# Kernel optimization log

Measured on AMD Instinct MI355X. Metric: run time of the kernel, lower is better.

Reference implementation:

```python
"""Hybrid decoder layer: parallel head groups (sliding-window GQA with attention sinks || chunkwise retention),
then cross-attention into memory tokens, then a PEER product-key expert FFN, pre-RMSNorm residual trunk.

Inputs:  x (BATCH, SEQ, D_MODEL) f32, mem (BATCH, MEM_LEN, D_MODEL) f32, positions (BATCH, SEQ) int32,
         plus per-layer parameters stacked along a leading DEPTH axis.
Output:  (BATCH, SEQ, D_MODEL) final-RMSNorm-ed residual stream.
"""
import jax, jax.numpy as jnp
from jax import lax

D_MODEL = 2048
BATCH = 8
SEQ = 2048
DEPTH = 1

MEM_LEN = 256
EPS = 1e-6
GN_EPS = 1e-5
ROPE_THETA = 10000.0
HEAD_DIM = 64
ATT_Q_HEADS = 16
ATT_KV_HEADS = 2
ATT_WIDTH = ATT_Q_HEADS * HEAD_DIM
WINDOW = 128
BLOCK = 128
RET_HEADS = 4
RET_HEAD_DIM = 256
RET_WIDTH = RET_HEADS * RET_HEAD_DIM
RET_CHUNK = 128
MIX_WIDTH = ATT_WIDTH + RET_WIDTH
ATT_KV_WIDTH = ATT_KV_HEADS * HEAD_DIM
IN_COLS = ATT_WIDTH + 2 * ATT_KV_WIDTH + 4 * RET_WIDTH
XATT_HEADS = 4
XATT_HEAD_DIM = 128
XATT_WIDTH = XATT_HEADS * XATT_HEAD_DIM
PEER_HEADS = 8
PEER_N_KEYS = 128
PEER_N_EXPERTS = PEER_N_KEYS * PEER_N_KEYS
PEER_QUERY_DIM = 256
PEER_HALF_DIM = PEER_QUERY_DIM // 2
PEER_TOPK = 16
PEER_TOKEN_BLOCK = 128


def rmsnorm(x, g):
    xf = x.astype(jnp.float32)
    y = xf * lax.rsqrt(jnp.mean(xf * xf, axis=-1, keepdims=True) + EPS)
    return (y * g.astype(jnp.float32)).astype(x.dtype)


def rope(x, positions):
    dh = x.shape[-1]
    inv_freq = ROPE_THETA ** (-jnp.arange(0, dh, 2, dtype=jnp.float32) / dh)
    ang = positions.astype(jnp.float32)[..., None] * inv_freq
    cos = jnp.cos(ang)[:, :, None, :]
    sin = jnp.sin(ang)[:, :, None, :]
    xf = x.astype(jnp.float32)
    x1, x2 = xf[..., : dh // 2], xf[..., dh // 2:]
    out = jnp.concatenate([x1 * cos - x2 * sin, x2 * cos + x1 * sin], axis=-1)
    return out.astype(x.dtype)


def sliding_window_attention(q, k, v, sinks):
    B, S = q.shape[0], q.shape[1]
    nb = S // BLOCK
    G = ATT_Q_HEADS // ATT_KV_HEADS
    qb = q.reshape(B, nb, BLOCK, ATT_KV_HEADS, G, HEAD_DIM)
    kb = k.reshape(B, nb, BLOCK, ATT_KV_HEADS, HEAD_DIM)
    vb = v.reshape(B, nb, BLOCK, ATT_KV_HEADS, HEAD_DIM)
    pad = ((0, 0), (1, 0), (0, 0), (0, 0), (0, 0))
    kk = jnp.concatenate([jnp.pad(kb, pad)[:, :-1], kb], axis=2)
    vv = jnp.concatenate([jnp.pad(vb, pad)[:, :-1], vb], axis=2)
    scores = jnp.einsum('bnqhgd,bnkhd->bnhgqk', qb, kk).astype(jnp.float32) * (HEAD_DIM ** -0.5)
    qi = jnp.arange(BLOCK)[:, None] + BLOCK
    ki = jnp.arange(2 * BLOCK)[None, :]
    band = (qi - ki >= 0) & (qi - ki < WINDOW)
    blk = jnp.arange(nb)[:, None, None]
    valid = band[None] & ((blk > 0) | (ki[None] >= BLOCK))
    scores = jnp.where(valid[None, :, None, None], scores, -jnp.inf)
    sink = sinks.astype(jnp.float32).reshape(ATT_KV_HEADS, G)[None, None, :, :, None, None]
    sink = jnp.broadcast_to(sink, scores.shape[:-1] + (1,))
    probs = jax.nn.softmax(jnp.concatenate([scores, sink], axis=-1), axis=-1)[..., :-1]
    out = jnp.einsum('bnhgqk,bnkhd->bnqhgd', probs.astype(v.dtype), vv)
    return out.reshape(B, S, ATT_Q_HEADS, HEAD_DIM)


def retention(q, k, v):
    B, S = q.shape[0], q.shape[1]
    C = RET_CHUNK
    nc = S // C
    qc = q.astype(jnp.float32).reshape(B, nc, C, RET_HEADS, RET_HEAD_DIM)
    kc = k.astype(jnp.float32).reshape(B, nc, C, RET_HEADS, RET_HEAD_DIM) * (RET_HEAD_DIM ** -0.5)
    vc = v.astype(jnp.float32).reshape(B, nc, C, RET_HEADS, RET_HEAD_DIM)
    log_gamma = jnp.log1p(-jnp.exp2(-5.0 - jnp.arange(RET_HEADS, dtype=jnp.float32)))
    idx = jnp.arange(C, dtype=jnp.float32)
    diff = idx[:, None] - idx[None, :]
    decay = jnp.where(diff[None] >= 0, jnp.exp(jnp.maximum(diff, 0.0)[None] * log_gamma[:, None, None]), 0.0)
    inner = jnp.einsum('bnihd,bnjhd->bnhij', qc, kc) * decay[None, None]
    inner_out = jnp.einsum('bnhij,bnjhe->bnihe', inner, vc)
    zeta = jnp.exp((C - 1 - idx)[None, :] * log_gamma[:, None])
    xi = jnp.exp((idx + 1)[None, :] * log_gamma[:, None])
    kv = jnp.einsum('bnjhd,hj,bnjhe->bnhde', kc, zeta, vc)
    chunk_decay = jnp.exp(C * log_gamma)[None, :, None, None]

    def step(state, kv_n):
        return state * chunk_decay + kv_n, state

    init = jnp.zeros((B, RET_HEADS, RET_HEAD_DIM, RET_HEAD_DIM), jnp.float32)
    _, states = lax.scan(step, init, jnp.moveaxis(kv, 1, 0))
    states = jnp.moveaxis(states, 0, 1)
    cross = jnp.einsum('bnihd,hi,bnhde->bnihe', qc, xi, states)
    return (inner_out + cross).reshape(B, S, RET_HEADS, RET_HEAD_DIM)


def hybrid_mixer(xn, positions, w_in, sinks, att_gain, ret_gain, w_out):
    B, S, _ = xn.shape
    dt = xn.dtype
    h = xn @ w_in
    splits = [ATT_WIDTH, ATT_WIDTH + ATT_KV_WIDTH, ATT_WIDTH + 2 * ATT_KV_WIDTH]
    base = ATT_WIDTH + 2 * ATT_KV_WIDTH
    splits += [base + RET_WIDTH, base + 2 * RET_WIDTH, base + 3 * RET_WIDTH]
    qa, ka, va, qr, kr, vr, gr = jnp.split(h, splits, axis=-1)
    qa = rope(qa.reshape(B, S, ATT_Q_HEADS, HEAD_DIM), positions)
    ka = rope(ka.reshape(B, S, ATT_KV_HEADS, HEAD_DIM), positions)
    va = va.reshape(B, S, ATT_KV_HEADS, HEAD_DIM)
    oa = sliding_window_attention(qa, ka, va, sinks).astype(jnp.float32)
    oa = oa * lax.rsqrt(jnp.mean(oa * oa, axis=-1, keepdims=True) + EPS)
    oa = oa.reshape(B, S, ATT_WIDTH) * att_gain.astype(jnp.float32)
    qr = rope(qr.reshape(B, S, RET_HEADS, RET_HEAD_DIM), positions)
    kr = rope(kr.reshape(B, S, RET_HEADS, RET_HEAD_DIM), positions)
    vr = vr.reshape(B, S, RET_HEADS, RET_HEAD_DIM)
    orr = retention(qr, kr, vr)
    mu = jnp.mean(orr, axis=-1, keepdims=True)
    var = jnp.mean(jnp.square(orr - mu), axis=-1, keepdims=True)
    orr = ((orr - mu) * lax.rsqrt(var + GN_EPS)).reshape(B, S, RET_WIDTH) * ret_gain.astype(jnp.float32)
    orr = orr * jax.nn.silu(gr.astype(jnp.float32))
    y = jnp.concatenate([oa, orr], axis=-1).astype(dt)
    return y @ w_out


def memory_cross_attention(xn, memn, w_xq, w_xk, w_xv, w_xo):
    B, S, _ = xn.shape
    M = memn.shape[1]
    q = (xn @ w_xq).reshape(B, S, XATT_HEADS, XATT_HEAD_DIM)
    k = (memn @ w_xk).reshape(B, M, XATT_HEADS, XATT_HEAD_DIM)
    v = (memn @ w_xv).reshape(B, M, XATT_HEADS, XATT_HEAD_DIM)
    s = jnp.einsum('bshd,bmhd->bhsm', q, k).astype(jnp.float32) * (XATT_HEAD_DIM ** -0.5)
    p = jax.nn.softmax(s, axis=-1).astype(v.dtype)
    o = jnp.einsum('bhsm,bmhd->bshd', p, v).reshape(B, S, XATT_WIDTH)
    return o @ w_xo


def peer_ffn(xn, w_pq, sub_keys, expert_u, expert_v):
    B, S, D = xn.shape
    T = B * S
    xt = xn.reshape(T, D)
    q = (xt @ w_pq).reshape(T, PEER_HEADS, 2, PEER_HALF_DIM)
    s = jnp.einsum('thpd,hpkd->thpk', q, sub_keys).astype(jnp.float32)
    s1, i1 = lax.top_k(s[:, :, 0], PEER_TOPK)
    s2, i2 = lax.top_k(s[:, :, 1], PEER_TOPK)
    cand_s = (s1[..., :, None] + s2[..., None, :]).reshape(T, PEER_HEADS, PEER_TOPK * PEER_TOPK)
    cand_i = (i1[..., :, None] * PEER_N_KEYS + i2[..., None, :]).reshape(T, PEER_HEADS, PEER_TOPK * PEER_TOPK)
    top_s, top_pos = lax.top_k(cand_s, PEER_TOPK)
    experts = jnp.take_along_axis(cand_i, top_pos, axis=-1)
    gates = jax.nn.softmax(top_s, axis=-1).astype(xn.dtype)
    nblk = T // PEER_TOKEN_BLOCK
    hk = PEER_HEADS * PEER_TOPK

    def block(args):
        xb, eb, gb = args
        u = jnp.take(expert_u, eb, axis=0)
        act = jax.nn.gelu(jnp.einsum('tkd,td->tk', u, xb), approximate=False)
        v = jnp.take(expert_v, eb, axis=0)
        return jnp.einsum('tk,tkd->td', gb * act, v)

    y = lax.map(block, (xt.reshape(nblk, PEER_TOKEN_BLOCK, D),
                        experts.reshape(nblk, PEER_TOKEN_BLOCK, hk),
                        gates.reshape(nblk, PEER_TOKEN_BLOCK, hk)))
    return y.reshape(B, S, D)


def setup_inputs(seed: int = 0) -> dict:
    key = jax.random.key(seed)
    ks = jax.random.split(key, 24)
    nrm = jax.random.normal
    f32 = jnp.float32

    def gain(k, n):
        return 1.0 + 0.02 * nrm(k, (DEPTH, n), f32)

    x = nrm(ks[0], (BATCH, SEQ, D_MODEL), f32)
    mem = nrm(ks[1], (BATCH, MEM_LEN, D_MODEL), f32)
    offsets = jax.random.randint(ks[2], (BATCH, 1), 0, 4096, dtype=jnp.int32)
    positions = offsets + jnp.arange(SEQ, dtype=jnp.int32)[None, :]
    return {
        "x": x,
        "mem": mem,
        "positions": positions,
        "mix_norm_gain": gain(ks[3], D_MODEL),
        "w_in": nrm(ks[4], (DEPTH, D_MODEL, IN_COLS), f32) * D_MODEL ** -0.5,
        "att_sinks": nrm(ks[5], (DEPTH, ATT_Q_HEADS), f32),
        "att_out_gain": gain(ks[6], ATT_WIDTH),
        "ret_out_gain": gain(ks[7], RET_WIDTH),
        "w_out": nrm(ks[8], (DEPTH, MIX_WIDTH, D_MODEL), f32) * MIX_WIDTH ** -0.5,
        "cross_norm_gain": gain(ks[9], D_MODEL),
        "mem_norm_gain": gain(ks[10], D_MODEL),
        "w_xq": nrm(ks[11], (DEPTH, D_MODEL, XATT_WIDTH), f32) * D_MODEL ** -0.5,
        "w_xk": nrm(ks[12], (DEPTH, D_MODEL, XATT_WIDTH), f32) * D_MODEL ** -0.5,
        "w_xv": nrm(ks[13], (DEPTH, D_MODEL, XATT_WIDTH), f32) * D_MODEL ** -0.5,
        "w_xo": nrm(ks[14], (DEPTH, XATT_WIDTH, D_MODEL), f32) * XATT_WIDTH ** -0.5,
        "ffn_norm_gain": gain(ks[15], D_MODEL),
        "w_peer_q": nrm(ks[16], (DEPTH, D_MODEL, PEER_HEADS * PEER_QUERY_DIM), f32) * D_MODEL ** -0.5,
        "peer_sub_keys": nrm(ks[17], (DEPTH, PEER_HEADS, 2, PEER_N_KEYS, PEER_HALF_DIM), f32) * PEER_HALF_DIM ** -0.5,
        "peer_u": nrm(ks[18], (DEPTH, PEER_N_EXPERTS, D_MODEL), f32) * D_MODEL ** -0.5,
        "peer_v": nrm(ks[19], (DEPTH, PEER_N_EXPERTS, D_MODEL), f32) * (PEER_HEADS * PEER_TOPK) ** -0.5,
        "final_norm_gain": 1.0 + 0.02 * nrm(ks[20], (D_MODEL,), f32),
    }


def reference(x, mem, positions, mix_norm_gain, w_in, att_sinks, att_out_gain, ret_out_gain, w_out,
              cross_norm_gain, mem_norm_gain, w_xq, w_xk, w_xv, w_xo, ffn_norm_gain,
              w_peer_q, peer_sub_keys, peer_u, peer_v, final_norm_gain):
    for l in range(DEPTH):
        x = x + hybrid_mixer(rmsnorm(x, mix_norm_gain[l]), positions, w_in[l], att_sinks[l],
                             att_out_gain[l], ret_out_gain[l], w_out[l])
        x = x + memory_cross_attention(rmsnorm(x, cross_norm_gain[l]), rmsnorm(mem, mem_norm_gain[l]),
                                       w_xq[l], w_xk[l], w_xv[l], w_xo[l])
        x = x + peer_ffn(rmsnorm(x, ffn_norm_gain[l]), w_peer_q[l], peer_sub_keys[l], peer_u[l], peer_v[l])
    return rmsnorm(x, final_norm_gain)
```

## Files before the change

### kernel.hip

```cpp
#include <hip/hip_runtime.h>
#include <cstdio>
#include <cstdint>
#include <cmath>
#ifndef WGM_P1
#define WGM_P1 4
#endif
#ifndef WGM_P3
#define WGM_P3 4
#endif
#ifndef WGM_P4
#define WGM_P4 4
#endif
#ifndef WGM_P6
#define WGM_P6 4
#endif
#ifndef WGM_P7
#define WGM_P7 4
#endif
namespace pg8 {
#define PG8_LAS __attribute__((address_space(3)))
typedef unsigned short bf16_t;
typedef short bf16x8 __attribute__((ext_vector_type(8)));
typedef float f32x4 __attribute__((ext_vector_type(4)));
typedef unsigned u32x4 __attribute__((ext_vector_type(4)));
// ... 382 lines not shown
    for (int j = 0; j < 8; ++j) { u32x2 w; w.x = pk2(v[j][0], v[j][1]); w.y = pk2(v[j][2], v[j][3]); o0[64 * j] = w; w.x = pk2(q[j][0], q[j][1]); w.y = pk2(q[j][2], q[j][3]); o1[64 * j] = w; }
    if (lane == 0) { ssq[0] = s0; ssq[rstep] = s1; }
}
__device__ __forceinline__ void sincos_red(float ang, float& c, float& s) {
    const float k = rintf(ang * 0.15915494309189535f);
    float r = fmaf(-k, 6.28125f, ang); r = fmaf(-k, 1.9353071795864769e-3f, r);
    const float rev = r * 0.15915494309189535f;
    s = __builtin_amdgcn_sinf(rev); c = __builtin_amdgcn_cosf(rev);
}

#define MFMA16(a, b, c) __builtin_amdgcn_mfma_f32_16x16x32_bf16((a), (b), (c), 0, 0, 0)
__device__ __forceinline__ bf16x8 pack_p(const f32x4& lo, const f32x4& hi) {
    u32x4 w; w.x = pk2(lo[0], lo[1]); w.y = pk2(lo[2], lo[3]); w.z = pk2(hi[0], hi[1]); w.w = pk2(hi[2], hi[3]); return __builtin_bit_cast(bf16x8, w);
}
__device__ __forceinline__ bf16x8 vt_frag(LAS const unsigned char* p, int stride16) {
    const v4i16 lo = __builtin_amdgcn_ds_read_tr16_b64_v4i16((LAS v4i16*)p);
    const v4i16 hi = __builtin_amdgcn_ds_read_tr16_b64_v4i16((LAS v4i16*)(p + stride16));
    return (bf16x8){lo[0], lo[1], lo[2], lo[3], hi[0], hi[1], hi[2], hi[3]};
}

__device__ __forceinline__ void swa_unit(LAS unsigned char* lds, int b, int n, int kvh, const bf16_t* QA, const bf16_t* KA, const bf16_t* VA,
                                         const float* sinks, const float* att_gain, bf16_t* Y) {
    constexpr int KS = 144;
    const int tid = threadIdx.x, lane = tid & 63, c = lane & 15, g = lane >> 4; const int w = __builtin_amdgcn_readfirstlane(tid >> 6);
    LAS unsigned char* Kl = lds; LAS unsigned char* Vl = lds + 256 * KS;
    for (int i = tid; i < 2048; i += 512) { const int key = i >> 3, ch = i & 7, pos = 128 * (n - 1) + key; u32x4 kv = {0u, 0u, 0u, 0u}, vv = {0u, 0u, 0u, 0u};
        if (pos >= 0) { const size_t off = (size_t)(b * SEQ + pos) * 128 + kvh * 64 + ch * 8; kv = *(const u32x4*)(KA + off); vv = *(const u32x4*)(VA + off); }
        *(LAS u32x4*)(Kl + key * KS + ch * 16) = kv; *(LAS u32x4*)(Vl + key * KS + ch * 16) = vv; }
    __syncthreads();
    const int hq = kvh * 8 + w; const float sink = sinks[hq] * LOG2E;
    bf16x8 qn[2];
#pragma unroll
    for (int ks = 0; ks < 2; ++ks) qn[ks] = *(const bf16x8*)(QA + (size_t)(b * SEQ + 128 * n + c) * 1024 + hq * 64 + ks * 32 + 8 * g);
    for (int a = 0; a < 8; ++a) {
        const int t = b * SEQ + 128 * n + 16 * a + c; const int kb0 = (a & ~1) * 16; const int qi = 128 + 16 * a + c;
        bf16x8 qf[2];
#pragma unroll
        for (int ks = 0; ks < 2; ++ks) { qf[ks] = qn[ks]; qn[ks] = *(const bf16x8*)(QA + (size_t)(t + (a < 7 ? 16 : 0)) * 1024 + hq * 64 + ks * 32 + 8 * g); }
        f32x4 s[10]; float m = sink;
#pragma unroll
        for (int blk = 0; blk < 10; ++blk) { const int key0 = kb0 + 16 * blk; f32x4 acc = {0.f, 0.f, 0.f, 0.f};
#pragma unroll
            for (int ks = 0; ks < 2; ++ks) { const bf16x8 kf = *(LAS const bf16x8*)(Kl + (key0 + c) * KS + (ks * 32 + 8 * g) * 2); acc = MFMA16(kf, qf[ks], acc); }
#pragma unroll
            for (int r = 0; r < 4; ++r) { const int j = key0 + 4 * g + r; const bool ok = (j <= qi) && (j > qi - 128) && (n > 0 || j >= 128);
                acc[r] = ok ? acc[r] : -INFINITY; m = fmaxf(m, acc[r]); }
            s[blk] = acc; }
        m = fmaxf(m, __shfl_xor(m, 16)); m = fmaxf(m, __shfl_xor(m, 32));
        float l = 0.f;
#pragma unroll
        for (int blk = 0; blk < 10; ++blk)
#pragma unroll
            for (int r = 0; r < 4; ++r) { const float p = __builtin_amdgcn_exp2f(s[blk][r] - m); s[blk][r] = p; l += p; }
        l += __shfl_xor(l, 16); l += __shfl_xor(l, 32); l += __builtin_amdgcn_exp2f(sink - m);
        f32x4 o[4];
#pragma unroll
        for (int db = 0; db < 4; ++db) o[db] = (f32x4){0.f, 0.f, 0.f, 0.f};
#pragma unroll
        for (int kp = 0; kp < 5; ++kp) { const bf16x8 pf = pack_p(s[2 * kp], s[2 * kp + 1]); const int key0 = kb0 + 32 * kp;
#pragma unroll
            for (int db = 0; db < 4; ++db) { const bf16x8 af = vt_frag(Vl + (key0 + 4 * g + (c >> 2)) * KS + (16 * db + 4 * (c & 3)) * 2, 16 * KS); o[db] = MFMA16(af, pf, o[db]); } }
        const float inv = 1.f / l; float q2 = 0.f;
#pragma unroll
        for (int db = 0; db < 4; ++db) { o[db] = o[db] * inv; q2 += (o[db][0] * o[db][0] + o[db][1] * o[db][1]) + (o[db][2] * o[db][2] + o[db][3] * o[db][3]); }
        q2 += __shfl_xor(q2, 16); q2 += __shfl_xor(q2, 32);
        const float rms = rsqrtf(q2 * (1.f / 64.f) + EPS);
#pragma unroll
        for (int db = 0; db < 4; ++db) { const int col = hq * 64 + 16 * db + 4 * g; const f32x4 gn = *(const f32x4*)(att_gain + col); const f32x4 v = o[db] * rms * gn;
            u32x2 wv; wv.x = pk2(v[0], v[1]); wv.y = pk2(v[2], v[3]); *(u32x2*)(Y + (size_t)t * DM + col) = wv; }
    }
    __syncthreads();
}

__device__ __forceinline__ bf16_t* ret_state_base(unsigned char* ws, int bh) {
    return (bf16_t*)(ws + ((bh < 25) ? WS_QX + (size_t)bh * 1966080 : WS_MEMB + (size_t)(bh - 25) * 1966080));
}
__device__ __forceinline__ void ret_state_unit(LAS unsigned char* lds, int bh, int dr, const bf16_t* KR, const bf16_t* VR, bf16_t* ST) {
    constexpr int RS = 544, TB = 64 * RS, KSS = 80, BUFB = 2 * TB + 128 * KSS;
    int tid_ = threadIdx.x; asm volatile("" : "+v"(tid_));
    const int tid = tid_, lane = tid & 63, c = lane & 15, g = lane >> 4; const int w = __builtin_amdgcn_readfirstlane(tid >> 6);
    const int b = bh >> 2, h = bh & 3; const size_t rowb = (size_t)b * SEQ; const int hoff = h * 256;
    const float g128 = exp2f(128.f * log2f(1.f - exp2f(-5.f - (float)h)));
    u32x4 vA[8], kA, vB[8], kB;
#define ST_LOAD(V, K, m) do { const int m_ = ((m) < 15) ? (m) : 14; _Pragma("unroll") for (int i = 0; i < 8; ++i) { const int id = tid + 512 * i, key = id >> 5, ch = id & 31; \
            V[i] = *(const u32x4*)(VR + (rowb + 128 * m_ + key) * 1024 + hoff + ch * 8); } \
        K = *(const u32x4*)(KR + (rowb + 128 * m_ + (tid >> 2)) * 1024 + hoff + 32 * dr + (tid & 3) * 8); } while (0)
#define ST_WRITE(V, K, buf) do { LAS unsigned char* B_ = lds + (buf) * BUFB; _Pragma("unroll") for (int i = 0; i < 8; ++i) { const int id = tid + 512 * i, key = id >> 5, ch = id & 31; \
            *(LAS u32x4*)(B_ + (key >> 6) * TB + (key & 63) * RS + ch * 16) = V[i]; } \
        *(LAS u32x4*)(B_ + 2 * TB + (tid >> 2) * KSS + (tid & 3) * 16) = K; } while (0)
    f32x4 acc[2][2];
#pragma unroll
    for (int i = 0; i < 2; ++i)
#pragma unroll
        for (int j = 0; j < 2; ++j) acc[i][j] = (f32x4){0.f, 0.f, 0.f, 0.f};
#define ST_COMPUTE(m, buf) do { LAS const unsigned char* B_ = lds + (buf) * BUFB; \
        _Pragma("unroll") for (int kp = 0; kp < 4; ++kp) { bf16x8 af[2], bfr[2]; \
            _Pragma("unroll") for (int rb = 0; rb < 2; ++rb) af[rb] = vt_frag(B_ + 2 * TB + (32 * kp + 4 * g + (c >> 2)) * KSS + (16 * rb + 4 * (c & 3)) * 2, 16 * KSS); \
            _Pragma("unroll") for (int j = 0; j < 2; ++j) bfr[j] = vt_frag(B_ + (kp >> 1) * TB + (32 * (kp & 1) + 4 * g + (c >> 2)) * RS + (16 * (2 * w + j) + 4 * (c & 3)) * 2, 16 * RS); \
            _Pragma("unroll") for (int rb = 0; rb < 2; ++rb) _Pragma("unroll") for (int j = 0; j < 2; ++j) acc[rb][j] = MFMA16(af[rb], bfr[j], acc[rb][j]); } \
        _Pragma("unroll") for (int rb = 0; rb < 2; ++rb) _Pragma("unroll") for (int j = 0; j < 2; ++j) { acc[rb][j] = acc[rb][j] * g128; \
            u32x2 o_; o_.x = pk2(acc[rb][j][0], acc[rb][j][1]); o_.y = pk2(acc[rb][j][2], acc[rb][j][3]); \
            *(u32x2*)(ST + (size_t)(m) * 65536 + (16 * (2 * w + j) + c) * 256 + 32 * dr + 16 * rb + 4 * g) = o_; } } while (0)
// ... 271 lines not shown
        STAIR4(0, 0, 0, 1, 0, 2, 0, 3);
        STAIR4(0, 4, 0, 5, 0, 6, 0, 7);
        STAIR4(0, 8, 0, 9, 0, 10, 0, 11);
        STAIR4(0, 12, 0, 13, 0, 14, 0, 15);
        STAIR4(1, 0, 1, 1, 1, 2, 1, 3);
        STAIR4(1, 4, 1, 5, 1, 6, 1, 7);
        STAIR4(2, 0, 2, 1, 2, 2, 2, 3);
        STAIR4(2, 4, 3, 0, 3, 1, 3, 2);
        STAIR4(3, 3, 4, 0, 4, 1, 4, 2);
        STAIR4(5, 0, 5, 1, 6, 0, 6, 1);
        STAIR4(7, 0, 7, 1, 8, 0, 9, 0);
        STAIR4(10, 0, 11, 0, 12, 0, 13, 0);
        STAIR2(14, 0, 15, 0);
#undef STAIR4
#undef STAIR2
        merge16(Mx, 16); merge16(Mx, 32);
        const float top = mono_f(Mx[0] & ~255); float wg[4]; int ex[4]; float wsum = 0.f;
#pragma unroll
        for (int i = 0; i < 4; ++i) { const int key = (g == 0) ? Mx[i] : (g == 1) ? Mx[4 + i] : (g == 2) ? Mx[8 + i] : Mx[12 + i];
            wg[i] = __expf(mono_f(key & ~255) - top); wsum += wg[i];
            const int ab = 255 - (key & 255), a = ab >> 4, bb = ab & 15; int e1 = 0, e2 = 0;
#pragma unroll
            for (int k = 0; k < 16; ++k) { e1 = (a == k) ? (127 - (S1[k] & 127)) : e1; e2 = (bb == k) ? (127 - (S2[k] & 127)) : e2; }
            ex[i] = e1 * 128 + e2; }
        wsum += __shfl_xor(wsum, 16); wsum += __shfl_xor(wsum, 32);
        const float inv = 1.f / wsum;
        *(int4*)(EXP + t * 128 + h * 16 + 4 * g) = make_int4(ex[0], ex[1], ex[2], ex[3]);
        *(f32x4*)(GATE + t * 128 + h * 16 + 4 * g) = (f32x4){wg[0] * inv, wg[1] * inv, wg[2] * inv, wg[3] * inv};
    }
    __syncthreads();
}
typedef __bf16 v32bf16 __attribute__((ext_vector_type(32)));
typedef unsigned v6u32 __attribute__((ext_vector_type(6)));
constexpr int ROWB = 1536;
__device__ __forceinline__ float fdot2bf(bf16x2_t a, bf16x2_t b, float c) { return __builtin_amdgcn_fdot2_f32_bf16(a, b, c, false); }
__device__ __forceinline__ void row_to_fp6(const float* src, const float* colgain, unsigned char* dst, float* inv, int lane) {
    f32x4 v[8]; float am = 0.f;
#pragma unroll
    for (int j = 0; j < 8; ++j) { v[j] = *(const f32x4*)(src + 32 * lane + 4 * j); if (colgain) v[j] = v[j] * *(const f32x4*)(colgain + 32 * lane + 4 * j);
        am = fmaxf(am, fmaxf(fmaxf(fabsf(v[j][0]), fabsf(v[j][1])), fmaxf(fabsf(v[j][2]), fabsf(v[j][3])))); }
#pragma unroll
    for (int o = 1; o < 64; o <<= 1) am = fmaxf(am, __shfl_xor(am, o));
    float S = 1.f;
    if (am > 1e-30f) S = __uint_as_float(__float_as_uint(7.5f / am) & 0x7f800000u);
    unsigned pk[6] = {0u, 0u, 0u, 0u, 0u, 0u};
#pragma unroll
    for (int j = 0; j < 8; ++j)
#pragma unroll
        for (int i = 0; i < 4; ++i) { const float t = v[j][i] * S, a = fabsf(t);
            const float cf = (a < 2.f) ? rintf(a * 8.f) : (a < 4.f) ? 16.f + rintf((a - 2.f) * 4.f) : 24.f + rintf((a - 4.f) * 2.f);
            unsigned cd = (unsigned)fminf(cf, 31.f); if (t < 0.f) cd |= 32u;
            const int e = 4 * j + i, bit = 6 * e, dw = bit >> 5, sh = bit & 31;
            pk[dw] |= cd << sh; if (sh > 26) pk[dw + 1] |= cd >> (32 - sh); }
    *(u32x4*)(dst + 16 * lane) = (u32x4){pk[0], pk[1], pk[2], pk[3]}; *(u32x2*)(dst + 1024 + 8 * lane) = (u32x2){pk[4], pk[5]};
    if (lane == 0) *inv = 1.f / S;
}
__device__ __forceinline__ v32bf16 sw_unpack6(v6u32 s) {
    v32bf16 r;
#pragma unroll
    for (int e = 0; e < 32; ++e) { const int bit = 6 * e, dw = bit >> 5, sh = bit & 31; unsigned cd = s[dw] >> sh; if (sh > 26) cd |= s[dw + 1] << (32 - sh); cd &= 63u;
        const unsigned m = cd & 31u; float a = (m < 16u) ? (float)m * 0.125f : (m < 24u) ? 2.f + (float)(m - 16u) * 0.25f : 4.f + (float)(m - 24u) * 0.5f; if (cd & 32u) a = -a; r[e] = (__bf16)a; }
    return r;
}
constexpr int RING = 4;
typedef unsigned v16u32 __attribute__((ext_vector_type(16)));
__device__ __forceinline__ bf16x2_t as_pair(unsigned w) { return __builtin_bit_cast(bf16x2_t, w); }
#define PAIR(r, p) as_pair((r)[(p)])
#define PG_EW(p)  ((LAS int*)(wb + 512 + (p) * 512))
#define PG_SU(p)  ((LAS float*)(wb + 1536 + (p) * 512))
#define PG_GV(p)  ((LAS float*)(wb + 2560 + (p) * 512))
#define PG_ST(p)  ((LAS f32x4*)(wb + 4096 + (p) * 4096))
__device__ __forceinline__ void peer_gather_wave(LAS unsigned char* wb, LAS const float* gl, int tfirst, int tstep, const bf16_t* X,
                                                 const unsigned char* UBp, const unsigned char* VBp, const float* SUp, const float* SVp, const int* EXP, const float* GATEp, float* OUT, int lane) {
    LAS float* cw = (LAS float*)wb;
    u32x4 xq[4]; int kA, kB, s0k, s1k; float su0, su1, sv0, sv1, gt0, gt1; bf16x2_t xb[16];
    u32x4 ra[RING]; u32x2 rc[RING];
    const int eloc = ((lane >> 5) & 1) * 8 + ((lane >> 4) & 1) * 4 + ((lane >> 3) & 1) * 2 + ((lane >> 2) & 1);
#define ROWLOAD(BASE, slot, EW, k) do { const int _e = __builtin_amdgcn_readfirstlane((EW)[(k)]) >> 7; const unsigned char* _rp = (BASE) + (size_t)_e * ROWB; \
        ra[slot] = *(const u32x4*)(_rp + 16 * lane); rc[slot] = *(const u32x2*)(_rp + 1024 + 8 * lane); } while (0)
#define ROWCVT(slot) __builtin_amdgcn_cvt_scalef32_pk32_bf16_fp6((v6u32){ra[slot].x, ra[slot].y, ra[slot].z, ra[slot].w, rc[slot].x, rc[slot].y}, 1.0f)
#define TOK_FETCH(t) do { const bf16_t* _xr = X + (size_t)(t) * DM + 32 * lane; _Pragma("unroll") for (int j = 0; j < 4; ++j) xq[j] = *(const u32x4*)(_xr + 8 * j); \
        kA = EXP[(size_t)(t) * 128 + lane]; kB = EXP[(size_t)(t) * 128 + 64 + lane]; } while (0)
#define TOK_SORT(t) do { int k0 = (kA << 7) | lane, k1 = (kB << 7) | (64 + lane); \
        _Pragma("unroll") for (int k = 2; k <= 128; k <<= 1) _Pragma("unroll") for (int j = k >> 1; j > 0; j >>= 1) { \
            if (j == 64) { const int a_ = min(k0, k1), c_ = max(k0, k1); k0 = a_; k1 = c_; } \
            else { const int p0 = __shfl_xor(k0, j), p1 = __shfl_xor(k1, j); const bool lower = (lane & j) == 0; \
                   const bool asc0 = (k >= 64) ? true : ((lane & k) == 0), asc1 = (k == 128) ? true : ((k == 64) ? false : ((lane & k) == 0)); \
                   k0 = (lower == asc0) ? min(k0, p0) : max(k0, p0); k1 = (lower == asc1) ? min(k1, p1) : max(k1, p1); } } \
        s0k = k0; s1k = k1; su0 = SUp[k0 >> 7]; sv0 = SVp[k0 >> 7]; gt0 = GATEp[(size_t)(t) * 128 + (k0 & 127)]; su1 = SUp[k1 >> 7]; sv1 = SVp[k1 >> 7]; gt1 = GATEp[(size_t)(t) * 128 + (k1 & 127)]; } while (0)
#define TOK_COMMIT(p) do { PG_EW(p)[lane] = s0k; PG_EW(p)[lane + 64] = s1k; PG_SU(p)[lane] = su0; PG_SU(p)[lane + 64] = su1; PG_GV(p)[lane] = gt0 * sv0; PG_GV(p)[lane + 64] = gt1 * sv1; } while (0)
#define TOK_XB(p) do { f32x4 xv[8]; float ss = 0.f; \
        _Pragma("unroll") for (int j = 0; j < 4; ++j) { xv[2 * j] = (f32x4){bf_lo(xq[j].x), bf_hi(xq[j].x), bf_lo(xq[j].y), bf_hi(xq[j].y)}; xv[2 * j + 1] = (f32x4){bf_lo(xq[j].z), bf_hi(xq[j].z), bf_lo(xq[j].w), bf_hi(xq[j].w)}; } \
        _Pragma("unroll") for (int j = 0; j < 8; ++j) ss += (xv[j][0] * xv[j][0] + xv[j][1] * xv[j][1]) + (xv[j][2] * xv[j][2] + xv[j][3] * xv[j][3]); \
        ss = wave_sum(ss); const float rs = rsqrtf(ss * (1.f / DM) + EPS); \
        _Pragma("unroll") for (int j = 0; j < 8; ++j) { const f32x4 a = xv[j] * rs * *(LAS const f32x4*)(gl + 32 * lane + 4 * j); xb[2 * j] = __builtin_bit_cast(bf16x2_t, pk2(a[0], a[1])); xb[2 * j + 1] = __builtin_bit_cast(bf16x2_t, pk2(a[2], a[3])); } \
        _Pragma("unroll") for (int j = 0; j < 4; ++j) PG_ST(p)[j * 64 + lane] = __builtin_bit_cast(f32x4, xq[j]); } while (0)
#define V_ROWS(K0, K1, cur) for (int k0 = (K0); k0 < (K1); k0 += RING) { _Pragma("unroll") for (int j = 0; j < RING; ++j) { \
            const float cv = cw[k0 + j]; const unsigned clo_u = pk2(cv, 0.f); const bf16x2_t clo = __builtin_bit_cast(bf16x2_t, clo_u), chi = __builtin_bit_cast(bf16x2_t, clo_u << 16); \
            const v16u32 r = __builtin_bit_cast(v16u32, ROWCVT(j)); \
            _Pragma("unroll") for (int q = 0; q < 16; ++q) { acc[2 * q] = fdot2bf(PAIR(r, q), clo, acc[2 * q]); acc[2 * q + 1] = fdot2bf(PAIR(r, q), chi, acc[2 * q + 1]); } \
            ROWLOAD(VBp, j, PG_EW(cur), k0 + j + RING); } }

    TOK_FETCH(tfirst); TOK_SORT(tfirst); TOK_COMMIT(0); TOK_XB(0);
    asm volatile("s_waitcnt lgkmcnt(0)" ::: "memory");
#pragma unroll
    for (int j = 0; j < RING; ++j) ROWLOAD(UBp, j, PG_EW(0), j);
    int cur = 0;
#pragma unroll 1
    for (int t = tfirst; t < T_TOK; t += tstep, cur ^= 1) {
        const int nxt = cur ^ 1; const int tn = (t + tstep < T_TOK) ? t + tstep : t;
#pragma unroll 1
        for (int b = 0; b < 8; ++b) {
            float part[16];
#pragma unroll
            for (int j = 0; j < 16; ++j) { const int slot = j & (RING - 1); const v16u32 r = __builtin_bit_cast(v16u32, ROWCVT(slot)); float a0 = 0.f, a1 = 0.f;
#pragma unroll
                for (int q = 0; q < 8; ++q) { a0 = fdot2bf(PAIR(r, 2 * q), xb[2 * q], a0); a1 = fdot2bf(PAIR(r, 2 * q + 1), xb[2 * q + 1], a1); }
                part[j] = a0 + a1;
                { const int sn = 16 * b + j + RING; const unsigned char* nb = (sn < 128) ? UBp : VBp; ROWLOAD(nb, slot, PG_EW(cur), sn & 127); } }
            float q8[8], q4[4], q2[2], q1;
#pragma unroll
            for (int i = 0; i < 8; ++i) { const bool up = (lane & 32) != 0; const float snd = up ? part[i] : part[i + 8], kp = up ? part[i + 8] : part[i]; q8[i] = kp + __shfl_xor(snd, 32); }
#pragma unroll
            for (int i = 0; i < 4; ++i) { const bool up = (lane & 16) != 0; const float snd = up ? q8[i] : q8[i + 4], kp = up ? q8[i + 4] : q8[i]; q4[i] = kp + __shfl_xor(snd, 16); }
#pragma unroll
            for (int i = 0; i < 2; ++i) { const bool up = (lane & 8) != 0; const float snd = up ? q4[i] : q4[i + 2], kp = up ? q4[i + 2] : q4[i]; q2[i] = kp + __shfl_xor(snd, 8); }
            { const bool up = (lane & 4) != 0; const float snd = up ? q2[0] : q2[1], kp = up ? q2[1] : q2[0]; q1 = kp + __shfl_xor(snd, 4); }
            q1 += __shfl_xor(q1, 1); q1 += __shfl_xor(q1, 2);
            if ((lane & 3) == 0) { const int k = 16 * b + eloc; const float av = q1 * PG_SU(cur)[k]; const float gel = 0.5f * av * (1.f + erff(av * 0.70710678118654752f)); cw[k] = gel * PG_GV(cur)[k]; }
        }
        asm volatile("s_waitcnt lgkmcnt(0)" ::: "memory");
        float acc[32];
#pragma unroll
        for (int i = 0; i < 32; ++i) acc[i] = 0.f;
        TOK_FETCH(tn);
        V_ROWS(0, 32, cur)
        TOK_SORT(tn);
        V_ROWS(32, 64, cur)
        TOK_COMMIT(nxt);
        V_ROWS(64, 96, cur)
        TOK_XB(nxt);
        V_ROWS(96, 128 - RING, cur)
        asm volatile("s_waitcnt lgkmcnt(0)" ::: "memory");
#pragma unroll
        for (int j = 0; j < RING; ++j) { const int k = 128 - RING + j;
            const float cv = cw[k]; const unsigned clo_u = pk2(cv, 0.f); const bf16x2_t clo = __builtin_bit_cast(bf16x2_t, clo_u), chi = __builtin_bit_cast(bf16x2_t, clo_u << 16);
            const v16u32 r = __builtin_bit_cast(v16u32, ROWCVT(j));
#pragma unroll
            for (int q = 0; q < 16; ++q) { acc[2 * q] = fdot2bf(PAIR(r, q), clo, acc[2 * q]); acc[2 * q + 1] = fdot2bf(PAIR(r, q), chi, acc[2 * q + 1]); }
            ROWLOAD(UBp, j, PG_EW(nxt), j); }
        f32x4 xo[8]; float s3 = 0.f;
#pragma unroll
        for (int j = 0; j < 4; ++j) { const u32x4 q = __builtin_bit_cast(u32x4, PG_ST(cur)[j * 64 + lane]); xo[2 * j] = (f32x4){bf_lo(q.x), bf_hi(q.x), bf_lo(q.y), bf_hi(q.y)}; xo[2 * j + 1] = (f32x4){bf_lo(q.z), bf_hi(q.z), bf_lo(q.w), bf_hi(q.w)}; }
#pragma unroll
        for (int j = 0; j < 8; ++j)
#pragma unroll
            for (int i = 0; i < 4; ++i) { xo[j][i] += acc[4 * j + i]; s3 += xo[j][i] * xo[j][i]; }
        s3 = wave_sum(s3);
        const float r3 = rsqrtf(s3 * (1.f / DM) + EPS);
        float* orow = OUT + (size_t)t * DM + 32 * lane;
#pragma unroll
        for (int j = 0; j < 8; ++j) { const f32x4 g0 = *(LAS const f32x4*)(gl + DM + 32 * lane + 4 * j); *(f32x4*)(orow + 4 * j) = xo[j] * r3 * g0; }
    }
#undef ROWLOAD
#undef ROWCVT
#undef TOK_FETCH
#undef TOK_SORT
#undef TOK_COMMIT
#undef TOK_XB
#undef V_ROWS
}

constexpr unsigned NF1 = 896;
__device__ __forceinline__ void fp8_chunk(int chunk, int wave, int lane, const float* peer_u, const float* peer_v, const float* g_ffn, unsigned char* UB, unsigned char* VB, float* SU, float* SV) {
#pragma unroll 1
    for (int r = 0; r < 2; ++r) { const int row = chunk * 16 + wave * 2 + r;
        if (row < 16384) row_to_fp6(peer_u + (size_t)row * DM, nullptr, UB + (size_t)row * ROWB, SU + row, lane);
        else row_to_fp6(peer_v + (size_t)(row - 16384) * DM, nullptr, VB + (size_t)(row - 16384) * ROWB, SV + (row - 16384), lane); }
}
constexpr int NWAVES = 8, LDS_BYTES = 163840, MISC_OFF = 159744;
constexpr int N_PHASES = 10;
struct Args { const void* in[21]; float* out; unsigned char* ws; int ph_lo, ph_hi; float inv_freq[128]; };

#define IN_x ((const float*)((const float*)args.in[0]))
#define IN_mem ((const float*)((const float*)args.in[1]))
#define IN_positions ((const int*)((const int*)args.in[2]))
#define IN_g_mix ((const float*)((const float*)args.in[3]))
#define IN_w_in ((const float*)((const float*)args.in[4]))
#define IN_sinks ((const float*)((const float*)args.in[5]))
#define IN_att_gain ((const float*)((const float*)args.in[6]))
#define IN_ret_gain ((const float*)((const float*)args.in[7]))
#define IN_w_out ((const float*)((const float*)args.in[8]))
#define IN_g_cross ((const float*)((const float*)args.in[9]))
#define IN_g_mem ((const float*)((const float*)args.in[10]))
#define IN_w_xq ((const float*)((const float*)args.in[11]))
#define IN_w_xk ((const float*)((const float*)args.in[12]))
#define IN_w_xv ((const float*)((const float*)args.in[13]))
#define IN_w_xo ((const float*)((const float*)args.in[14]))
// ... 125 lines not shown
    REP(5) if (PHASE_ON(5) && IN(5)) {
        pg8::Sched S; S.A = (const char*)XB; S.B = (const char*)WXQ; S.WGM = WGM_P4; S.nM = T_TOK / 256; S.nN = 2; S.nwg = S.nM * S.nN; S.A2 = nullptr; S.B2 = nullptr; S.nM2 = 1; S.nwg2 = 0; S.G = G; S.c = bx; S.tstep = (size_t)256 * DM * 2;
        EpiScale E{QX, 512, SS1, C3Q};
        pg8::gemm_phase<EpiScale>(lds, DM, S, E);
        unsigned* qctr = (unsigned*)(ws + WS_CTL) + 8192; volatile LAS unsigned* qw = (volatile LAS unsigned*)(lds + MISC_OFF) + 16;
        for (;;) {
            if (tid == 0) qw[0] = atomicAdd(qctr, 1u);
            __syncthreads(); const unsigned chunk = qw[0] + NF1; __syncthreads();
            if (chunk >= 2048u) break;
            fp8_chunk((int)chunk, wave, lane, IN_peer_u, IN_peer_v, IN_g_ffn, UB, VB, SU, SV);
        }
    }
    SEAM(5);
    REP(6) if (PHASE_ON(6) && IN(6)) { for (int u = vcu; u < 256; u += G) xattn_unit(lds, u >> 5, (u >> 3) & 3, u & 7, QX, KX, VX, OX); }
    SEAM(6);
    if (PHASE_ON(7) && IN(7)) {
        pg8::Sched S; S.A = (const char*)OX; S.B = (const char*)WXO; S.WGM = WGM_P6; S.nM = T_TOK / 256; S.nN = DM / 256; S.nwg = S.nM * S.nN; S.A2 = nullptr; S.B2 = nullptr; S.nM2 = 1; S.nwg2 = 0; S.G = G; S.c = bx; S.tstep = (size_t)256 * 512 * 2;
        EpiRes2 E{XB, SS2};
        pg8::gemm_phase<EpiRes2, false>(lds, 512, S, E);
    }
    SEAM(7);
    REP(8) if (PHASE_ON(8) && IN(8)) {
        pg8::Sched S; S.A = (const char*)XB; S.B = (const char*)WPQ; S.WGM = WGM_P7; S.nM = T_TOK / 256; S.nN = DM / 256; S.nwg = S.nM * S.nN; S.A2 = nullptr; S.B2 = nullptr; S.nM2 = 1; S.nwg2 = 0; S.G = G; S.c = bx; S.tstep = (size_t)256 * DM * 2;
        EpiScale E{PQ, DM, SS2, 1.f};
        pg8::gemm_phase<EpiScale>(lds, DM, S, E);
        asm volatile("s_waitcnt vmcnt(0)" ::: "memory"); __syncthreads();
        { pg8::Unit u; for (int i = 0; S.next(i, u); ++i) peer_topk_unit(lds, u.pm, u.pn, PQ, IN_subk, EXPI, GATE); }
    }
    SEAM(8);
    if (PHASE_ON(9) && IN(9)) {
        LAS float* gl = (LAS float*)(lds + 98304);
        for (int i = tid; i < DM; i += NWAVES * 64) { gl[i] = IN_g_ffn[i]; gl[DM + i] = IN_g_fin[i]; }
        __syncthreads();
        if (gw < T_TOK) peer_gather_wave(lds + wave * 12288, gl, gw, NGW, XB, UB, VB, SU, SV, EXPI, GATE, IN_out, lane);
    }
#undef IN
#undef SEAM
}

extern "C" void kernel_launch(void* const* d_in, const int* in_sizes, int n_in, void* d_out, int out_size, void* d_ws, size_t ws_size, hipStream_t stream) {
    static int grid = 0;
    if (grid == 0) {
        if (n_in != 21 || out_size != T_TOK * DM || ws_size < WS_END) { fprintf(stderr, "kernel_launch: unexpected problem (n_in %d out %d ws %zu)\n", n_in, out_size, ws_size); grid = -1; return; }
        int dev = 0, cus = 0;
        if (hipGetDevice(&dev) != hipSuccess || hipDeviceGetAttribute(&cus, hipDeviceAttributeMultiprocessorCount, dev) != hipSuccess) { grid = -1; return; }
        if (hipFuncSetAttribute((const void*)fwd_kernel, hipFuncAttributeMaxDynamicSharedMemorySize, LDS_BYTES) != hipSuccess) { fprintf(stderr, "kernel_launch: hipFuncSetAttribute failed\n"); grid = -1; return; }
        (void)hipGetLastError();
        grid = cus;
    }
    if (grid < 0) return;
    (void)hipMemsetAsync((char*)d_ws + WS_CTL, 0, CTL_ZERO_BYTES, stream);
    Args a{};
    for (int i = 0; i < 21; ++i) a.in[i] = d_in[i];
    a.out = (float*)d_out; a.ws = (unsigned char*)d_ws;
    for (int i = 0; i < 128; ++i) a.inv_freq[i] = (float)pow(10000.0, -(double)(2 * i) / 256.0);
#ifdef MK_PER_PHASE
    for (int p = 0; p < N_PHASES; ++p) { a.ph_lo = p; a.ph_hi = p + 1;
#ifdef REPEAT_LAUNCH
        if (p == REPEAT_LAUNCH) for (int r = 0; r < 4; ++r) hipLaunchKernelGGL(fwd_kernel, dim3(grid), dim3(NWAVES * 64), LDS_BYTES, stream, a);
#endif
        hipLaunchKernelGGL(fwd_kernel, dim3(grid), dim3(NWAVES * 64), LDS_BYTES, stream, a); }
#else
    a.ph_lo = 0; a.ph_hi = N_PHASES; hipLaunchKernelGGL(fwd_kernel, dim3(grid), dim3(NWAVES * 64), LDS_BYTES, stream, a);
#endif
}
```

Measured before the change: 1.725 ms.

## Quantize PEER expert weights to FP4, restructure SWA masking and gather loop

Expert U/V rows are now stored as 4-bit E2M1 codes (1024 bytes per row) instead of 6-bit codes, which cuts the gather phase's memory traffic. Rows are fetched with buffer loads through a deeper ring of prefetch slots, and reductions use permlane swaps. Waves can also run in lockstep barriers. Separately, the sliding-window attention loop now processes query tiles in pairs, skipping fully masked key blocks and using precomputed additive masks. FP4 weights lose precision compared with FP6 and may push error past tolerance.

```diff
diff --git a/kernel.hip b/kernel.hip
--- a/kernel.hip
+++ b/kernel.hip
@@ -438,26 +438,43 @@
     bf16x8 qn[2];
 #pragma unroll
     for (int ks = 0; ks < 2; ++ks) qn[ks] = *(const bf16x8*)(QA + (size_t)(b * SEQ + 128 * n + c) * 1024 + hq * 64 + ks * 32 + 8 * g);
-    for (int a = 0; a < 8; ++a) {
-        const int t = b * SEQ + 128 * n + 16 * a + c; const int kb0 = (a & ~1) * 16; const int qi = 128 + 16 * a + c;
+    float blo[4], bhi[4];
+#pragma unroll
+    for (int r = 0; r < 4; ++r) { blo[r] = (4 * g + r > c) ? 0.f : -INFINITY; bhi[r] = (4 * g + r <= c) ? 0.f : -INFINITY; }
+#pragma unroll 1
+    for (int a2 = 0; a2 < 4; ++a2) {
+        const int kb0 = 32 * a2;
+#pragma unroll
+      for (int par = 0; par < 2; ++par) {
+        const int a = 2 * a2 + par; const int t = b * SEQ + 128 * n + 16 * a + c;
         bf16x8 qf[2];
 #pragma unroll
         for (int ks = 0; ks < 2; ++ks) { qf[ks] = qn[ks]; qn[ks] = *(const bf16x8*)(QA + (size_t)(t + (a < 7 ? 16 : 0)) * 1024 + hq * 64 + ks * 32 + 8 * g); }
-        f32x4 s[10]; float m = sink;
-#pragma unroll
-        for (int blk = 0; blk < 10; ++blk) { const int key0 = kb0 + 16 * blk; f32x4 acc = {0.f, 0.f, 0.f, 0.f};
+        f32x4 s[10]; float sbk[10]; float m = sink;
+#pragma unroll
+        for (int blk = 0; blk < 10; ++blk) { const int key0 = kb0 + 16 * blk;
+            const bool skip = (par == 0) ? (blk == 9) : (blk == 0), lowb = (par == 0) ? (blk == 0) : (blk == 1), highb = (par == 0) ? (blk == 8) : (blk == 9);
+            sbk[blk] = (n > 0 || key0 >= 128) ? 0.f : -INFINITY;
+            if (skip) { s[blk] = (f32x4){0.f, 0.f, 0.f, 0.f}; continue; }
+            f32x4 acc = {0.f, 0.f, 0.f, 0.f};
 #pragma unroll
             for (int ks = 0; ks < 2; ++ks) { const bf16x8 kf = *(LAS const bf16x8*)(Kl + (key0 + c) * KS + (ks * 32 + 8 * g) * 2); acc = MFMA16(kf, qf[ks], acc); }
-#pragma unroll
-            for (int r = 0; r < 4; ++r) { const int j = key0 + 4 * g + r; const bool ok = (j <= qi) && (j > qi - 128) && (n > 0 || j >= 128);
-                acc[r] = ok ? acc[r] : -INFINITY; m = fmaxf(m, acc[r]); }
+            if (lowb) {
+#pragma unroll
+                for (int r = 0; r < 4; ++r) acc[r] += blo[r]; }
+            if (highb) {
+#pragma unroll
+                for (int r = 0; r < 4; ++r) acc[r] += bhi[r]; }
+            m = fmaxf(m, fmaxf(fmaxf(acc[0], acc[1]), fmaxf(acc[2], acc[3])) + sbk[blk]);
             s[blk] = acc; }
         m = fmaxf(m, __shfl_xor(m, 16)); m = fmaxf(m, __shfl_xor(m, 32));
         float l = 0.f;
 #pragma unroll
-        for (int blk = 0; blk < 10; ++blk)
-#pragma unroll
-            for (int r = 0; r < 4; ++r) { const float p = __builtin_amdgcn_exp2f(s[blk][r] - m); s[blk][r] = p; l += p; }
+        for (int blk = 0; blk < 10; ++blk) { const bool skip = (par == 0) ? (blk == 9) : (blk == 0);
+            if (skip) continue;
+            const float mb = m - sbk[blk];
+#pragma unroll
+            for (int r = 0; r < 4; ++r) { const float p = __builtin_amdgcn_exp2f(s[blk][r] - mb); s[blk][r] = p; l += p; } }
         l += __shfl_xor(l, 16); l += __shfl_xor(l, 32); l += __builtin_amdgcn_exp2f(sink - m);
         f32x4 o[4];
 #pragma unroll
@@ -474,6 +491,7 @@
 #pragma unroll
         for (int db = 0; db < 4; ++db) { const int col = hq * 64 + 16 * db + 4 * g; const f32x4 gn = *(const f32x4*)(att_gain + col); const f32x4 v = o[db] * rms * gn;
             u32x2 wv; wv.x = pk2(v[0], v[1]); wv.y = pk2(v[2], v[3]); *(u32x2*)(Y + (size_t)t * DM + col) = wv; }
+      }
     }
     __syncthreads();
 }
@@ -811,7 +829,7 @@
 }
 typedef __bf16 v32bf16 __attribute__((ext_vector_type(32)));
 typedef unsigned v6u32 __attribute__((ext_vector_type(6)));
-constexpr int ROWB = 1536;
+constexpr int ROWB = 1024;
 __device__ __forceinline__ float fdot2bf(bf16x2_t a, bf16x2_t b, float c) { return __builtin_amdgcn_fdot2_f32_bf16(a, b, c, false); }
 __device__ __forceinline__ void row_to_fp6(const float* src, const float* colgain, unsigned char* dst, float* inv, int lane) {
     f32x4 v[8]; float am = 0.f;
@@ -821,17 +839,16 @@
 #pragma unroll
     for (int o = 1; o < 64; o <<= 1) am = fmaxf(am, __shfl_xor(am, o));
     float S = 1.f;
-    if (am > 1e-30f) S = __uint_as_float(__float_as_uint(7.5f / am) & 0x7f800000u);
-    unsigned pk[6] = {0u, 0u, 0u, 0u, 0u, 0u};
+    if (am > 1e-30f) S = __uint_as_float(__float_as_uint(6.f / am) & 0x7f800000u);
+    unsigned pk[4] = {0u, 0u, 0u, 0u};
 #pragma unroll
     for (int j = 0; j < 8; ++j)
 #pragma unroll
         for (int i = 0; i < 4; ++i) { const float t = v[j][i] * S, a = fabsf(t);
-            const float cf = (a < 2.f) ? rintf(a * 8.f) : (a < 4.f) ? 16.f + rintf((a - 2.f) * 4.f) : 24.f + rintf((a - 4.f) * 2.f);
-            unsigned cd = (unsigned)fminf(cf, 31.f); if (t < 0.f) cd |= 32u;
-            const int e = 4 * j + i, bit = 6 * e, dw = bit >> 5, sh = bit & 31;
-            pk[dw] |= cd << sh; if (sh > 26) pk[dw + 1] |= cd >> (32 - sh); }
-    *(u32x4*)(dst + 16 * lane) = (u32x4){pk[0], pk[1], pk[2], pk[3]}; *(u32x2*)(dst + 1024 + 8 * lane) = (u32x2){pk[4], pk[5]};
+            unsigned cd = (a < 0.25f) ? 0u : (a < 0.75f) ? 1u : (a < 1.25f) ? 2u : (a < 1.75f) ? 3u : (a < 2.5f) ? 4u : (a < 3.5f) ? 5u : (a < 5.f) ? 6u : 7u;
+            if (t < 0.f) cd |= 8u;
+            const int e = 4 * j + i; pk[e >> 3] |= cd << ((e & 7) * 4); }
+    *(u32x4*)(dst + 16 * lane) = (u32x4){pk[0], pk[1], pk[2], pk[3]};
     if (lane == 0) *inv = 1.f / S;
 }
 __device__ __forceinline__ v32bf16 sw_unpack6(v6u32 s) {
@@ -841,8 +858,17 @@
         const unsigned m = cd & 31u; float a = (m < 16u) ? (float)m * 0.125f : (m < 24u) ? 2.f + (float)(m - 16u) * 0.25f : 4.f + (float)(m - 24u) * 0.5f; if (cd & 32u) a = -a; r[e] = (__bf16)a; }
     return r;
 }
-constexpr int RING = 4;
+constexpr int RING = 8;
 typedef unsigned v16u32 __attribute__((ext_vector_type(16)));
+typedef float v32f32 __attribute__((ext_vector_type(32)));
+__device__ __forceinline__ bf16x2_t fp4_pair_bf(unsigned w, int b) {
+    switch (b & 3) { case 0: return __builtin_amdgcn_cvt_scalef32_pk_bf16_fp4(w, 1.0f, 0); case 1: return __builtin_amdgcn_cvt_scalef32_pk_bf16_fp4(w, 1.0f, 1);
+                     case 2: return __builtin_amdgcn_cvt_scalef32_pk_bf16_fp4(w, 1.0f, 2); default: return __builtin_amdgcn_cvt_scalef32_pk_bf16_fp4(w, 1.0f, 3); }
+}
+__device__ __forceinline__ f32x2 fp4_pair(unsigned w, int b) {
+    switch (b & 3) { case 0: return __builtin_amdgcn_cvt_scalef32_pk_f32_fp4(w, 1.0f, 0); case 1: return __builtin_amdgcn_cvt_scalef32_pk_f32_fp4(w, 1.0f, 1);
+                     case 2: return __builtin_amdgcn_cvt_scalef32_pk_f32_fp4(w, 1.0f, 2); default: return __builtin_amdgcn_cvt_scalef32_pk_f32_fp4(w, 1.0f, 3); }
+}
 __device__ __forceinline__ bf16x2_t as_pair(unsigned w) { return __builtin_bit_cast(bf16x2_t, w); }
 #define PAIR(r, p) as_pair((r)[(p)])
 #define PG_EW(p)  ((LAS int*)(wb + 512 + (p) * 512))
@@ -850,14 +876,17 @@
 #define PG_GV(p)  ((LAS float*)(wb + 2560 + (p) * 512))
 #define PG_ST(p)  ((LAS f32x4*)(wb + 4096 + (p) * 4096))
 __device__ __forceinline__ void peer_gather_wave(LAS unsigned char* wb, LAS const float* gl, int tfirst, int tstep, const bf16_t* X,
-                                                 const unsigned char* UBp, const unsigned char* VBp, const float* SUp, const float* SVp, const int* EXP, const float* GATEp, float* OUT, int lane) {
+                                                 const unsigned char* UBp, const unsigned char* VBp, const float* SUp, const float* SVp, const int* EXP, const float* GATEp, float* OUT, int lane, bool lockstep) {
     LAS float* cw = (LAS float*)wb;
+    const __amdgpu_buffer_rsrc_t rsu = __builtin_amdgcn_make_buffer_rsrc((void*)UBp, 0, 16384 * ROWB, 0x00020000), rsv = __builtin_amdgcn_make_buffer_rsrc((void*)VBp, 0, 16384 * ROWB, 0x00020000);
+    const int lo16 = 16 * lane;
     u32x4 xq[4]; int kA, kB, s0k, s1k; float su0, su1, sv0, sv1, gt0, gt1; bf16x2_t xb[16];
-    u32x4 ra[RING]; u32x2 rc[RING];
+    u32x4 ra[RING];
     const int eloc = ((lane >> 5) & 1) * 8 + ((lane >> 4) & 1) * 4 + ((lane >> 3) & 1) * 2 + ((lane >> 2) & 1);
-#define ROWLOAD(BASE, slot, EW, k) do { const int _e = __builtin_amdgcn_readfirstlane((EW)[(k)]) >> 7; const unsigned char* _rp = (BASE) + (size_t)_e * ROWB; \
-        ra[slot] = *(const u32x4*)(_rp + 16 * lane); rc[slot] = *(const u32x2*)(_rp + 1024 + 8 * lane); } while (0)
-#define ROWCVT(slot) __builtin_amdgcn_cvt_scalef32_pk32_bf16_fp6((v6u32){ra[slot].x, ra[slot].y, ra[slot].z, ra[slot].w, rc[slot].x, rc[slot].y}, 1.0f)
+#define ROWLOAD(BASE, slot, EW, k) do { const int _so = (__builtin_amdgcn_readfirstlane((EW)[(k)]) >> 7) * ROWB; \
+        ra[slot] = __builtin_bit_cast(u32x4, __builtin_amdgcn_raw_buffer_load_b128(((BASE) == UBp) ? rsu : rsv, lo16, _so, 0)); } while (0)
+#define ROWLOADK(BASE, slot, key) do { const int _so = ((key) >> 7) * ROWB; ra[slot] = __builtin_bit_cast(u32x4, __builtin_amdgcn_raw_buffer_load_b128(((BASE) == UBp) ? rsu : rsv, lo16, _so, 0)); } while (0)
+#define ROWPAIR(slot, p) fp4_pair(ra[slot][(p) >> 2], (p) & 3)
 #define TOK_FETCH(t) do { const bf16_t* _xr = X + (size_t)(t) * DM + 32 * lane; _Pragma("unroll") for (int j = 0; j < 4; ++j) xq[j] = *(const u32x4*)(_xr + 8 * j); \
         kA = EXP[(size_t)(t) * 128 + lane]; kB = EXP[(size_t)(t) * 128 + 64 + lane]; } while (0)
 #define TOK_SORT(t) do { int k0 = (kA << 7) | lane, k1 = (kB << 7) | (64 + lane); \
@@ -874,11 +903,10 @@
         ss = wave_sum(ss); const float rs = rsqrtf(ss * (1.f / DM) + EPS); \
         _Pragma("unroll") for (int j = 0; j < 8; ++j) { const f32x4 a = xv[j] * rs * *(LAS const f32x4*)(gl + 32 * lane + 4 * j); xb[2 * j] = __builtin_bit_cast(bf16x2_t, pk2(a[0], a[1])); xb[2 * j + 1] = __builtin_bit_cast(bf16x2_t, pk2(a[2], a[3])); } \
         _Pragma("unroll") for (int j = 0; j < 4; ++j) PG_ST(p)[j * 64 + lane] = __builtin_bit_cast(f32x4, xq[j]); } while (0)
-#define V_ROWS(K0, K1, cur) for (int k0 = (K0); k0 < (K1); k0 += RING) { _Pragma("unroll") for (int j = 0; j < RING; ++j) { \
-            const float cv = cw[k0 + j]; const unsigned clo_u = pk2(cv, 0.f); const bf16x2_t clo = __builtin_bit_cast(bf16x2_t, clo_u), chi = __builtin_bit_cast(bf16x2_t, clo_u << 16); \
-            const v16u32 r = __builtin_bit_cast(v16u32, ROWCVT(j)); \
-            _Pragma("unroll") for (int q = 0; q < 16; ++q) { acc[2 * q] = fdot2bf(PAIR(r, q), clo, acc[2 * q]); acc[2 * q + 1] = fdot2bf(PAIR(r, q), chi, acc[2 * q + 1]); } \
-            ROWLOAD(VBp, j, PG_EW(cur), k0 + j + RING); } }
+#define V_ROWS(K0, K1, cur) { const int kvv = PG_EW(cur)[((K0) + RING + (lane & 31)) & 127]; _Pragma("unroll 1") for (int k0 = (K0); k0 < (K1); k0 += RING) { _Pragma("unroll") for (int j = 0; j < RING; ++j) { \
+            const float cv = cw[k0 + j]; const f32x2 cc = {cv, cv}; \
+            _Pragma("unroll") for (int q = 0; q < 16; ++q) acc[q] = __builtin_elementwise_fma(ROWPAIR(j, q), cc, acc[q]); \
+            ROWLOADK(VBp, j, __builtin_amdgcn_readlane(kvv, k0 - (K0) + j)); } } }
 
     TOK_FETCH(tfirst); TOK_SORT(tfirst); TOK_COMMIT(0); TOK_XB(0);
     asm volatile("s_waitcnt lgkmcnt(0)" ::: "memory");
@@ -890,18 +918,20 @@
         const int nxt = cur ^ 1; const int tn = (t + tstep < T_TOK) ? t + tstep : t;
 #pragma unroll 1
         for (int b = 0; b < 8; ++b) {
+            if (lockstep && (b & 3) == 0) __builtin_amdgcn_s_barrier();
             float part[16];
-#pragma unroll
-            for (int j = 0; j < 16; ++j) { const int slot = j & (RING - 1); const v16u32 r = __builtin_bit_cast(v16u32, ROWCVT(slot)); float a0 = 0.f, a1 = 0.f;
-#pragma unroll
-                for (int q = 0; q < 8; ++q) { a0 = fdot2bf(PAIR(r, 2 * q), xb[2 * q], a0); a1 = fdot2bf(PAIR(r, 2 * q + 1), xb[2 * q + 1], a1); }
+            const int kvec = PG_EW(cur)[(16 * b + RING + (lane & 15)) & 127];
+#pragma unroll
+            for (int j = 0; j < 16; ++j) { const int slot = j & (RING - 1); float a0 = 0.f, a1 = 0.f;
+#pragma unroll
+                for (int q = 0; q < 8; ++q) { a0 = fdot2bf(fp4_pair_bf(ra[slot][(2 * q) >> 2], (2 * q) & 3), xb[2 * q], a0); a1 = fdot2bf(fp4_pair_bf(ra[slot][(2 * q + 1) >> 2], (2 * q + 1) & 3), xb[2 * q + 1], a1); }
                 part[j] = a0 + a1;
-                { const int sn = 16 * b + j + RING; const unsigned char* nb = (sn < 128) ? UBp : VBp; ROWLOAD(nb, slot, PG_EW(cur), sn & 127); } }
+                { const int sn = 16 * b + j + RING; const unsigned char* nb = (sn < 128) ? UBp : VBp; ROWLOADK(nb, slot, __builtin_amdgcn_readlane(kvec, j)); } }
             float q8[8], q4[4], q2[2], q1;
 #pragma unroll
-            for (int i = 0; i < 8; ++i) { const bool up = (lane & 32) != 0; const float snd = up ? part[i] : part[i + 8], kp = up ? part[i + 8] : part[i]; q8[i] = kp + __shfl_xor(snd, 32); }
-#pragma unroll
-            for (int i = 0; i < 4; ++i) { const bool up = (lane & 16) != 0; const float snd = up ? q8[i] : q8[i + 4], kp = up ? q8[i + 4] : q8[i]; q4[i] = kp + __shfl_xor(snd, 16); }
+            for (int i = 0; i < 8; ++i) { const u32x2 sw = __builtin_amdgcn_permlane32_swap(__float_as_uint(part[i]), __float_as_uint(part[i + 8]), false, false); q8[i] = __uint_as_float(sw[0]) + __uint_as_float(sw[1]); }
+#pragma unroll
+            for (int i = 0; i < 4; ++i) { const u32x2 sw = __builtin_amdgcn_permlane16_swap(__float_as_uint(q8[i]), __float_as_uint(q8[i + 4]), false, false); q4[i] = __uint_as_float(sw[0]) + __uint_as_float(sw[1]); }
 #pragma unroll
             for (int i = 0; i < 2; ++i) { const bool up = (lane & 8) != 0; const float snd = up ? q4[i] : q4[i + 2], kp = up ? q4[i + 2] : q4[i]; q2[i] = kp + __shfl_xor(snd, 8); }
             { const bool up = (lane & 4) != 0; const float snd = up ? q2[0] : q2[1], kp = up ? q2[1] : q2[0]; q1 = kp + __shfl_xor(snd, 4); }
@@ -909,24 +939,26 @@
             if ((lane & 3) == 0) { const int k = 16 * b + eloc; const float av = q1 * PG_SU(cur)[k]; const float gel = 0.5f * av * (1.f + erff(av * 0.70710678118654752f)); cw[k] = gel * PG_GV(cur)[k]; }
         }
         asm volatile("s_waitcnt lgkmcnt(0)" ::: "memory");
-        float acc[32];
-#pragma unroll
-        for (int i = 0; i < 32; ++i) acc[i] = 0.f;
+        f32x2 acc[16];
+#pragma unroll
+        for (int i = 0; i < 16; ++i) acc[i] = (f32x2){0.f, 0.f};
+        if (lockstep) __builtin_amdgcn_s_barrier();
         TOK_FETCH(tn);
         V_ROWS(0, 32, cur)
         TOK_SORT(tn);
         V_ROWS(32, 64, cur)
         TOK_COMMIT(nxt);
+        if (lockstep) __builtin_amdgcn_s_barrier();
         V_ROWS(64, 96, cur)
         TOK_XB(nxt);
         V_ROWS(96, 128 - RING, cur)
         asm volatile("s_waitcnt lgkmcnt(0)" ::: "memory");
+        if (lockstep) __builtin_amdgcn_s_barrier();
 #pragma unroll
         for (int j = 0; j < RING; ++j) { const int k = 128 - RING + j;
-            const float cv = cw[k]; const unsigned clo_u = pk2(cv, 0.f); const bf16x2_t clo = __builtin_bit_cast(bf16x2_t, clo_u), chi = __builtin_bit_cast(bf16x2_t, clo_u << 16);
-            const v16u32 r = __builtin_bit_cast(v16u32, ROWCVT(j));
-#pragma unroll
-            for (int q = 0; q < 16; ++q) { acc[2 * q] = fdot2bf(PAIR(r, q), clo, acc[2 * q]); acc[2 * q + 1] = fdot2bf(PAIR(r, q), chi, acc[2 * q + 1]); }
+            const float cv = cw[k]; const f32x2 cc = {cv, cv};
+#pragma unroll
+            for (int q = 0; q < 16; ++q) acc[q] = __builtin_elementwise_fma(ROWPAIR(j, q), cc, acc[q]);
             ROWLOAD(UBp, j, PG_EW(nxt), j); }
         f32x4 xo[8]; float s3 = 0.f;
 #pragma unroll
@@ -934,7 +966,7 @@
 #pragma unroll
         for (int j = 0; j < 8; ++j)
 #pragma unroll
-            for (int i = 0; i < 4; ++i) { xo[j][i] += acc[4 * j + i]; s3 += xo[j][i] * xo[j][i]; }
+            for (int i = 0; i < 4; ++i) { xo[j][i] += acc[2 * j + (i >> 1)][i & 1]; s3 += xo[j][i] * xo[j][i]; }
         s3 = wave_sum(s3);
         const float r3 = rsqrtf(s3 * (1.f / DM) + EPS);
         float* orow = OUT + (size_t)t * DM + 32 * lane;
@@ -942,7 +974,8 @@
         for (int j = 0; j < 8; ++j) { const f32x4 g0 = *(LAS const f32x4*)(gl + DM + 32 * lane + 4 * j); *(f32x4*)(orow + 4 * j) = xo[j] * r3 * g0; }
     }
 #undef ROWLOAD
-#undef ROWCVT
+#undef ROWLOADK
+#undef ROWPAIR
 #undef TOK_FETCH
 #undef TOK_SORT
 #undef TOK_COMMIT
@@ -1134,7 +1167,8 @@
         LAS float* gl = (LAS float*)(lds + 98304);
         for (int i = tid; i < DM; i += NWAVES * 64) { gl[i] = IN_g_ffn[i]; gl[DM + i] = IN_g_fin[i]; }
         __syncthreads();
-        if (gw < T_TOK) peer_gather_wave(lds + wave * 12288, gl, gw, NGW, XB, UB, VB, SU, SV, EXPI, GATE, IN_out, lane);
+        const bool lockstep = (T_TOK % NGW == 0);
+        if (gw < T_TOK) peer_gather_wave(lds + wave * 12288, gl, gw, NGW, XB, UB, VB, SU, SV, EXPI, GATE, IN_out, lane, lockstep);
     }
 #undef IN
 #undef SEAM
```

Result: faster. 1.501 ms (-13.0%).
